# Optimization experiments

Measured on AMD Instinct MI355X. Metric: run time of the kernel, lower is better.

## Reference

```python
"""One inference step of a bidirectional diffusion / flow-matching backbone.

The trunk layer is a Conformer-style macaron: half-step SwiGLU FFN -> token-mixing block -> half-step SwiGLU FFN. Every sub-layer uses sandwich RMSNorm (pre and post) and adaLN modulation, where shift/scale/gate come from SiLU(cond) @ w_mod + b_mod. The token-mixing block follows the Griffin-style parallel merge. One combined input projection feeds all branches:
  branch A: bidirectional RWKV-7 time mixing (8 heads x 64). It has a data-dependent decay, a generalized delta-rule vector state update, one scan per direction with separate decay / in-context-rate parameters, and the two directions are summed.
  branch B: short gated convolution y = B * conv3(C * x_in), depthwise width 3, centred.
Each branch is projected to D_MODEL, the branches are merged by per-channel sigmoid gates, and one output projection follows.

Context tokens form an un-noised prefix that uses the same weights. They are modulated by c_ctx and read only context tokens. Latent RWKV scans start from the final context scan state of their own direction. The convolution treats context and latent as separate sequences; on latents it runs along grid rows (GRID_W columns).

Inputs:
  x_prompt   (BATCH, SEQ, D_MODEL)        context tokens of new requests
  x_sample   (DEC_BATCH, DEC_SEQ, D_MODEL) noisy latent tokens (grid rows = DEC_SEQ // GRID_W)
  c          (DEC_BATCH, D_MODEL)          conditioning vectors of the denoising requests
  state_rwkv (DEC_BATCH, DEPTH, 2, N_HEADS_RWKV, HEAD_SIZE, HEAD_SIZE) cached final context
             scan states [direction 0 = forward, 1 = backward], state[v_dim, k_dim]
  c_ctx      (D_MODEL,)                    learned context modulation vector
  ... layer weights (leading DEPTH axis)

Returns the tuple (y_prompt, y_sample, new_state_rwkv):
  y_prompt       (BATCH, SEQ, D_MODEL)
  y_sample       (DEC_BATCH, DEC_SEQ, D_MODEL)
  new_state_rwkv (BATCH, DEPTH, 2, N_HEADS_RWKV, HEAD_SIZE, HEAD_SIZE) final context scan states
"""
import jax, jax.numpy as jnp
from jax import lax
import numpy as np

D_MODEL = 1024
BATCH = 16
SEQ = 256
DEPTH = 1
DEC_BATCH = 2
DEC_SEQ = 2048

GRID_W = 64
HEAD_SIZE = 64
D_RWKV = D_MODEL // 2
N_HEADS_RWKV = D_RWKV // HEAD_SIZE
D_CONV = D_MODEL // 2
CONV_WIDTH = 3
LORA_DECAY = 64
LORA_ICLR = 64
D_FF = 2816
N_DIR = 2
N_MOD = 9
N_NORMS = 6
EPS_RMS = 1e-6
EPS_GN = 64e-5
HALF_STEP = 0.5
D_IN = 4 * D_RWKV + 3 * D_CONV + 2 * D_MODEL


def rms_norm(x, g):
    xf = x.astype(jnp.float32)
    y = xf * lax.rsqrt(jnp.mean(xf * xf, -1, keepdims=True) + EPS_RMS)
    return (y * g.astype(jnp.float32)).astype(x.dtype)


def modulate(h, shift, scale):
    return h * (1 + scale) + shift


def swiglu(h, w13, w2):
    gt, up = jnp.split(h @ w13, 2, -1)
    return (jax.nn.silu(gt) * up) @ w2


def token_shift(h, direction):
    if direction == 0:
        return jnp.pad(h[:, :-1], ((0, 0), (1, 0), (0, 0)))
    return jnp.pad(h[:, 1:], ((0, 0), (0, 1), (0, 0)))


def conv3_centred(u, w, b, axis):
    n = u.shape[axis]
    pad = [(0, 0)] * u.ndim
    pad[axis] = (1, 1)
    up = jnp.pad(u, pad)
    left = lax.slice_in_dim(up, 0, n, axis=axis)
    mid = lax.slice_in_dim(up, 1, n + 1, axis=axis)
    right = lax.slice_in_dim(up, 2, n + 2, axis=axis)
    return left * w[0] + mid * w[1] + right * w[2] + b


def rwkv7_scan(r, w, k, v, kk, a, s0, reverse):
    def step(S, inp):
        r_t, w_t, k_t, v_t, kk_t, a_t = inp
        sa = jnp.einsum('bhij,bhj->bhi', S, -kk_t)
        S = (S * w_t[:, :, None, :]
             + sa[..., None] * (kk_t * a_t)[:, :, None, :]
             + v_t[..., None] * k_t[:, :, None, :])
        return S, jnp.einsum('bhij,bhj->bhi', S, r_t)
    xs = tuple(jnp.moveaxis(t, 1, 0) for t in (r, w, k, v, kk, a))
    s_final, y = lax.scan(step, s0, xs, reverse=reverse)
    return jnp.moveaxis(y, 0, 1), s_final


def token_mixer(h, s0, p, latent):
    B, T, _ = h.shape
    H, N = N_HEADS_RWKV, HEAD_SIZE
    f32 = jnp.float32
    sizes = (D_RWKV,) * 4 + (D_CONV,) * 3 + (D_MODEL,) * 2
    idx = [int(i) for i in np.cumsum(sizes)[:-1]]
    r, k, v, g, cb, cc, xc, gate_a, gate_b = jnp.split(h @ p['w_in'], idx, -1)

    def heads(t):
        return t.astype(f32).reshape(B, T, H, N)
    r_h, k_h, v_h = heads(r), heads(k), heads(v)
    kk = k_h * p['k_k'].astype(f32).reshape(H, N)
    kk = kk * lax.rsqrt(jnp.sum(kk * kk, -1, keepdims=True) + 1e-12)
    k_a = p['k_a'].astype(f32).reshape(H, N)
    r_k = p['r_k'].astype(f32)
    mu = p['mu_shift']
    ys, finals, bonus = [], [], []
    for d in range(N_DIR):
        sh = token_shift(h, d) - h
        xw = h + mu[d, 0] * sh
        xa = h + mu[d, 1] * sh
        w_log = -jax.nn.softplus(-(p['decay_w0'][d] + jnp.tanh(xw @ p['decay_w1'][d]) @ p['decay_w2'][d]).astype(f32)) - 0.5
        decay = heads(jnp.exp(-jnp.exp(w_log)))
        a_d = heads(jax.nn.sigmoid((p['iclr_a0'][d] + (xa @ p['iclr_a1'][d]) @ p['iclr_a2'][d]).astype(f32)))
        k_d = k_h * (1 + (a_d - 1) * k_a)
        y_d, s_d = rwkv7_scan(r_h, decay, k_d, v_h, kk, a_d, s0[:, d].astype(f32), reverse=(d == 1))
        ys.append(y_d)
        finals.append(s_d)
        bonus.append(jnp.sum(r_h * k_d * r_k, -1, keepdims=True))
    y = ys[0] + ys[1]
    mean = jnp.mean(y, -1, keepdims=True)
    var = jnp.var(y, -1, keepdims=True)
    y = ((y - mean) * lax.rsqrt(var + EPS_GN)).reshape(B, T, D_RWKV)
    y = y * p['gn_gain'].astype(f32) + p['gn_bias'].astype(f32)
    y = y + ((bonus[0] + bonus[1]) * v_h).reshape(B, T, D_RWKV)
    y = y * jax.nn.sigmoid(g.astype(f32))
    y_a = y.astype(h.dtype) @ p['w_branch_a']
    new_state = jnp.stack(finals, 1)

    u = cc * xc
    if latent:
        rows = T // GRID_W
        conv = conv3_centred(u.reshape(B, rows, GRID_W, D_CONV), p['conv_w'], p['conv_b'], 2).reshape(B, T, D_CONV)
    else:
        conv = conv3_centred(u, p['conv_w'], p['conv_b'], 1)
    y_b = (cb * conv) @ p['w_branch_b']

    merged = jax.nn.sigmoid(gate_a) * y_a + jax.nn.sigmoid(gate_b) * y_b
    return merged @ p['w_out'], new_state


def trunk_layer(x, mod, s0, p, latent):
    m = jnp.split(mod, N_MOD, -1)
    gn = p['norm_g']
    h = modulate(rms_norm(x, gn[0]), m[0], m[1])
    x = x + HALF_STEP * m[2] * rms_norm(swiglu(h, p['ffn1_w13'], p['ffn1_w2']), gn[1])
    h = modulate(rms_norm(x, gn[2]), m[3], m[4])
    out, s_fin = token_mixer(h, s0, p, latent)
    x = x + m[5] * rms_norm(out, gn[3])
    h = modulate(rms_norm(x, gn[4]), m[6], m[7])
    x = x + HALF_STEP * m[8] * rms_norm(swiglu(h, p['ffn2_w13'], p['ffn2_w2']), gn[5])
    return x, s_fin


def setup_inputs(seed: int = 0) -> dict:
    key = jax.random.key(seed)
    ks = jax.random.split(key, 32)
    nrm = lambda k, shape, s: jax.random.normal(k, shape, jnp.float32) * s
    L, D = DEPTH, D_MODEL
    return {
        'x_prompt': nrm(ks[0], (BATCH, SEQ, D), 1.0),
        'x_sample': nrm(ks[1], (DEC_BATCH, DEC_SEQ, D), 1.0),
        'c': nrm(ks[2], (DEC_BATCH, D), 1.0),
        'state_rwkv': nrm(ks[3], (DEC_BATCH, L, N_DIR, N_HEADS_RWKV, HEAD_SIZE, HEAD_SIZE), 0.5),
        'c_ctx': nrm(ks[4], (D,), 1.0),
        'w_mod': nrm(ks[5], (L, D, N_MOD * D), 0.5 * D ** -0.5),
        'b_mod': nrm(ks[6], (L, N_MOD * D), 0.02),
        'norm_g': 1.0 + nrm(ks[7], (L, N_NORMS, D), 0.02),
        'ffn1_w13': nrm(ks[8], (L, D, 2 * D_FF), D ** -0.5),
        'ffn1_w2': nrm(ks[9], (L, D_FF, D), D_FF ** -0.5),
        'ffn2_w13': nrm(ks[10], (L, D, 2 * D_FF), D ** -0.5),
        'ffn2_w2': nrm(ks[11], (L, D_FF, D), D_FF ** -0.5),
        'w_in': nrm(ks[12], (L, D, D_IN), D ** -0.5),
        'mu_shift': jax.random.uniform(ks[13], (L, N_DIR, 2, D), jnp.float32),
        'decay_w0': 1.0 + nrm(ks[14], (L, N_DIR, D_RWKV), 0.5),
        'decay_w1': nrm(ks[15], (L, N_DIR, D, LORA_DECAY), 0.3 * D ** -0.5),
        'decay_w2': nrm(ks[16], (L, N_DIR, LORA_DECAY, D_RWKV), 0.3 * LORA_DECAY ** -0.5),
        'iclr_a0': nrm(ks[17], (L, N_DIR, D_RWKV), 0.3),
        'iclr_a1': nrm(ks[18], (L, N_DIR, D, LORA_ICLR), 0.3 * D ** -0.5),
        'iclr_a2': nrm(ks[19], (L, N_DIR, LORA_ICLR, D_RWKV), 0.3 * LORA_ICLR ** -0.5),
        'k_k': 0.85 + nrm(ks[20], (L, D_RWKV), 0.05),
        'k_a': 1.0 + nrm(ks[21], (L, D_RWKV), 0.05),
        'r_k': nrm(ks[22], (L, N_HEADS_RWKV, HEAD_SIZE), 0.1),
        'gn_gain': 1.0 + nrm(ks[23], (L, D_RWKV), 0.02),
        'gn_bias': nrm(ks[24], (L, D_RWKV), 0.02),
        'conv_w': nrm(ks[25], (L, CONV_WIDTH, D_CONV), CONV_WIDTH ** -0.5),
        'conv_b': nrm(ks[26], (L, D_CONV), 0.02),
        'w_branch_a': nrm(ks[27], (L, D_RWKV, D), D_RWKV ** -0.5),
        'w_branch_b': nrm(ks[28], (L, D_CONV, D), D_CONV ** -0.5),
        'w_out': nrm(ks[29], (L, D, D), D ** -0.5),
    }


def reference(x_prompt, x_sample, c, state_rwkv, c_ctx, w_mod, b_mod, norm_g,
              ffn1_w13, ffn1_w2, ffn2_w13, ffn2_w2, w_in, mu_shift,
              decay_w0, decay_w1, decay_w2, iclr_a0, iclr_a1, iclr_a2,
              k_k, k_a, r_k, gn_gain, gn_bias, conv_w, conv_b,
              w_branch_a, w_branch_b, w_out):
    y_prompt, y_sample = x_prompt, x_sample
    ctx_states = []
    for l in range(DEPTH):
        p = {
            'norm_g': norm_g[l], 'ffn1_w13': ffn1_w13[l], 'ffn1_w2': ffn1_w2[l],
            'ffn2_w13': ffn2_w13[l], 'ffn2_w2': ffn2_w2[l], 'w_in': w_in[l],
            'mu_shift': mu_shift[l], 'decay_w0': decay_w0[l], 'decay_w1': decay_w1[l],
            'decay_w2': decay_w2[l], 'iclr_a0': iclr_a0[l], 'iclr_a1': iclr_a1[l],
            'iclr_a2': iclr_a2[l], 'k_k': k_k[l], 'k_a': k_a[l], 'r_k': r_k[l],
            'gn_gain': gn_gain[l], 'gn_bias': gn_bias[l], 'conv_w': conv_w[l],
            'conv_b': conv_b[l], 'w_branch_a': w_branch_a[l], 'w_branch_b': w_branch_b[l],
            'w_out': w_out[l],
        }
        mod_ctx = (jax.nn.silu(c_ctx)[None] @ w_mod[l] + b_mod[l])[:, None, :]
        mod_lat = (jax.nn.silu(c) @ w_mod[l] + b_mod[l])[:, None, :]
        s0_ctx = jnp.zeros((y_prompt.shape[0], N_DIR, N_HEADS_RWKV, HEAD_SIZE, HEAD_SIZE), jnp.float32)
        y_prompt, s_ctx = trunk_layer(y_prompt, mod_ctx, s0_ctx, p, latent=False)
        ctx_states.append(s_ctx)
        y_sample, _ = trunk_layer(y_sample, mod_lat, state_rwkv[:, l], p, latent=True)
    new_state_rwkv = jnp.stack(ctx_states, 1)
    return (y_prompt, y_sample, new_state_rwkv)
```

## Files before the change

### kernel.hip

```cpp
#include <hip/hip_runtime.h>
#include <hip/hip_cooperative_groups.h>
#include <cstdio>
namespace cg = cooperative_groups;

typedef unsigned short bf16_t;
typedef short bf16x8 __attribute__((ext_vector_type(8)));
typedef float f32x4 __attribute__((ext_vector_type(4)));
typedef unsigned u32x4 __attribute__((ext_vector_type(4)));
typedef unsigned u32x2 __attribute__((ext_vector_type(2)));

constexpr int DM = 1024, NTOK = 8192, NCTX = 4096, DFF = 2816, NIN = 6144, ZLD = 6144, DR = 512;
constexpr int NTHREADS = 512;
#define REPEAT_MASK 0
constexpr int LDS_STAGE = 131072;
constexpr int LDS_BYTES = LDS_STAGE + 16;

constexpr size_t SZ_W13 = (size_t)5632 * 1024 * 2, SZ_W2 = (size_t)1024 * 2816 * 2;
constexpr size_t OFF_W13A = 0;
constexpr size_t OFF_W2A = OFF_W13A + SZ_W13;
constexpr size_t OFF_W13B = OFF_W2A + SZ_W2;
constexpr size_t OFF_W2B = OFF_W13B + SZ_W13;
constexpr size_t OFF_WIN = OFF_W2B + SZ_W2;
constexpr size_t OFF_WA = OFF_WIN + (size_t)6144 * 1024 * 2;
constexpr size_t OFF_WB = OFF_WA + (size_t)1024 * 512 * 2;
constexpr size_t OFF_WO = OFF_WB + (size_t)1024 * 512 * 2;
constexpr size_t OFF_L2 = OFF_WO + (size_t)1024 * 1024 * 2;
constexpr size_t OFF_MOD = OFF_L2 + (size_t)4 * 512 * 64 * 2;
constexpr size_t OFF_BONUS = OFF_MOD + (size_t)2 * 3 * 9216 * 4;
constexpr size_t OFF_H = OFF_BONUS + (size_t)2 * 8192 * 8 * 4;
constexpr size_t OFF_R1 = OFF_H + (size_t)8192 * 1024 * 2;
constexpr size_t OFF_R2 = OFF_R1 + (size_t)8192 * 6144 * 2;
constexpr size_t OFF_BAR = OFF_R2 + (size_t)72 * 1024 * 1024;
constexpr size_t WS_END = OFF_BAR + 16384;
constexpr size_t R2_KK = 0;
constexpr size_t R2_WD = R2_KK + (size_t)8192 * 512 * 2;
constexpr size_t R2_KD = R2_WD + (size_t)2 * 8192 * 512 * 4;
constexpr size_t R2_BB = R2_KD + (size_t)2 * 8192 * 512 * 2;
constexpr size_t R2_YA = 0;
constexpr size_t R2_YB = R2_YA + (size_t)8192 * 512 * 2;
constexpr size_t R2_GA = R2_YB + (size_t)8192 * 512 * 2;
constexpr size_t R2_GB = R2_GA + (size_t)8192 * 1024 * 2;

struct Params {
    const float* in[30];
    float* out;
    char* ws;
    int phase_lo, phase_hi;
};


typedef const __attribute__((address_space(4))) Params KParams;
__device__ __forceinline__ KParams* kargs() {
    KParams* k = (KParams*)__builtin_amdgcn_kernarg_segment_ptr();
    asm volatile("" : "+s"(k));
    return k;
}

__device__ __forceinline__ int tid_l() { int t = threadIdx.x; asm volatile("" : "+v"(t)); return t; }
__device__ __forceinline__ float bf2f(unsigned short u) { return __uint_as_float(((unsigned)u) << 16); }
__device__ __forceinline__ float bflo(unsigned u) { return __uint_as_float(u << 16); }
__device__ __forceinline__ float bfhi(unsigned u) { return __uint_as_float(u & 0xffff0000u); }
__device__ __forceinline__ unsigned pk_bf16(float lo, float hi) { unsigned r; asm("v_cvt_pk_bf16_f32 %0, %1, %2" : "=v"(r) : "v"(lo), "v"(hi)); return r; }
__device__ __forceinline__ void st_wt16(void* p, u32x4 v) { asm volatile("global_store_dwordx4 %0, %1, off sc1\n\ts_nop 1" :: "v"(p), "v"(v) : "memory"); }
__device__ __forceinline__ void st_wt16f_nc(void* p, f32x4 v) { asm volatile("global_store_dwordx4 %0, %1, off sc1\n\ts_nop 1" :: "v"(p), "v"(v)); }
__device__ __forceinline__ void st_wt8_nc(void* p, u32x2 v) { asm volatile("global_store_dwordx2 %0, %1, off sc1\n\ts_nop 1" :: "v"(p), "v"(v)); }
__device__ __forceinline__ __amdgpu_buffer_rsrc_t mk_rsrc(const void* p, unsigned bytes) {
    const unsigned long long a = (unsigned long long)p;
    const unsigned lo = __builtin_amdgcn_readfirstlane((unsigned)a), hi = __builtin_amdgcn_readfirstlane((unsigned)(a >> 32));
    return __builtin_amdgcn_make_buffer_rsrc((void*)(((unsigned long long)hi << 32) | lo), (short)0, (int)bytes, 0x00020000);
}
__device__ __forceinline__ void bst16(__amdgpu_buffer_rsrc_t r, unsigned byteoff, u32x4 v) { __builtin_amdgcn_raw_buffer_store_b128(v, r, byteoff, 0, 16); }
__device__ __forceinline__ void bst8(__amdgpu_buffer_rsrc_t r, unsigned byteoff, u32x2 v) { __builtin_amdgcn_raw_buffer_store_b64(v, r, byteoff, 0, 16); }
__device__ __forceinline__ float sigm(float x) { return __builtin_amdgcn_rcpf(1.0f + __expf(-x)); }
__device__ __forceinline__ float wave_sum(float v) {
#pragma unroll
    for (int o = 32; o > 0; o >>= 1) v += __shfl_xor(v, o);
    return v;
}
template <int CTRL> __device__ __forceinline__ float dppf(float x) {
    return __int_as_float(__builtin_amdgcn_update_dpp(0, __float_as_int(x), CTRL, 0xf, 0xf, true));
}
__device__ __forceinline__ float red16(float x) {
    x += dppf<0xB1>(x);
    x += dppf<0x4E>(x);
    x += dppf<0x141>(x);
    x += dppf<0x140>(x);
    return x;
}

__device__ __forceinline__ void conv_tile_w(char* wl, const float* __restrict__ src, int src_ld, int k0, int c0,
                                            bf16_t* __restrict__ dst, int dst_ld, int n0, const float* __restrict__ mu, int mode, const int lane) {
    float v[64];
    const float* s = src + (size_t)k0 * src_ld + c0 + lane;
#pragma unroll
    for (int i = 0; i < 64; ++i) v[i] = __builtin_nontemporal_load(s + (size_t)i * src_ld);
    if (mode) {
#pragma unroll
        for (int i = 0; i < 64; ++i) { const float m = mu[k0 + i]; v[i] *= (mode == 1) ? m : (1.0f - m); }
    }
#pragma unroll
    for (int q = 0; q < 8; ++q) {
        u32x4 o;
#pragma unroll
        for (int i = 0; i < 4; ++i) o[i] = pk_bf16(v[8 * q + 2 * i], v[8 * q + 2 * i + 1]);
        *(u32x4*)(wl + lane * 144 + q * 16) = o;
    }
    asm volatile("s_waitcnt lgkmcnt(0)" ::: "memory");
    const __amdgpu_buffer_rsrc_t drsrc = mk_rsrc(dst, 0x7fffffffu);
#pragma unroll
    for (int i = 0; i < 8; ++i) {
        const int id = i * 64 + lane, r = id >> 3, ch = id & 7;
        const u32x4 o = *(const u32x4*)(wl + r * 144 + ch * 16);
        bst16(drsrc, (unsigned)(((n0 + r) * dst_ld + k0 + ch * 8) * 2), o);
    }
    asm volatile("s_waitcnt lgkmcnt(0)" ::: "memory");
}

__device__ void phase_convert(char* shm) {
    KParams* kp = kargs();
    float* lds = (float*)shm;
    const int tid = tid_l(), lane = tid & 63, wave = __builtin_amdgcn_readfirstlane(tid >> 6);
    float* sc = lds;
    float* red = lds + 3072;
    char* wl = shm + 20480 + wave * (64 * 144);
    for (int i = tid; i < 3072; i += NTHREADS) {
        const int mi = i >> 10, k = i & 1023;
        const float cv = (mi == 0) ? kp->in[4][k] : kp->in[2][(mi - 1) * 1024 + k];
        sc[i] = cv * sigm(cv);
    }
    __syncthreads();
    float* modp = (float*)(kp->ws + OFF_MOD);
    for (int task = blockIdx.x; task < 288; task += gridDim.x) {
        const int kh = task / 144, cgp = task % 144, col = cgp * 64 + lane;
        const int kb = kh * 512 + wave * 64;
        const float* wm = kp->in[5] + (size_t)kb * 9216 + col;
        float a0 = 0.f, a1 = 0.f, a2 = 0.f;
#pragma unroll 16
        for (int i = 0; i < 64; ++i) {
            const float w = __builtin_nontemporal_load(wm + (size_t)i * 9216);
            a0 += sc[kb + i] * w; a1 += sc[1024 + kb + i] * w; a2 += sc[2048 + kb + i] * w;
        }
        red[(wave * 3 + 0) * 64 + lane] = a0; red[(wave * 3 + 1) * 64 + lane] = a1; red[(wave * 3 + 2) * 64 + lane] = a2;
        __syncthreads();
        if (tid < 192) {
            const int m = tid >> 6, cc = tid & 63;
            float s = kh == 0 ? kp->in[6][cgp * 64 + cc] : 0.f;
#pragma unroll
            for (int g = 0; g < 8; ++g) s += red[(g * 3 + m) * 64 + cc];
            modp[(kh * 3 + m) * 9216 + cgp * 64 + cc] = s;
        }
        __syncthreads();
    }
    constexpr int T_W13 = 88 * 16, T_W2 = 16 * 44, T_WIN = 88 * 16, T_LORA = 8 * 16, T_WAB = 16 * 8, T_WO = 16 * 16, T_L2 = 32;
    constexpr int TOTAL = 2 * T_W13 + 2 * T_W2 + T_WIN + T_LORA + 2 * T_WAB + T_WO + T_L2;
    for (int id0 = blockIdx.x * 8 + wave; id0 < TOTAL; id0 += gridDim.x * 8) {
        int id = id0;
        if (id < 2 * T_W13) {
            const int which = id / T_W13; id -= which * T_W13;
            const int nt = id >> 4, kt = id & 15, j = nt >> 2, w = nt & 3;
            const int c0 = (w < 2) ? (128 * j + 64 * w) : (2816 + 128 * j + 64 * (w - 2));
            conv_tile_w(wl, kp->in[which ? 10 : 8], 5632, kt * 64, c0, (bf16_t*)(kp->ws + (which ? OFF_W13B : OFF_W13A)), 1024, nt * 64, nullptr, 0, lane);
            continue;
        }
        id -= 2 * T_W13;
        if (id < 2 * T_W2) {
            const int which = id / T_W2; id -= which * T_W2;
// ... 205 lines not shown
        LDB(B1, 1, 1); STAGE(SB(1, 0), b3, voffB);
        BAR; WAIT_L(0); MMA(0, 1, At, B1); BAR;
        LDA(At, 1, 1); STAGE(SA(1, 0), a3, voffA);
        BAR; WAIT_L(0); MMA(1, 0, At, B0); BAR; SCHED;
        STAGE(SB(1, 1), b3 + hstepB, voffB);
        WAIT_V(6); BAR; MMA(1, 1, At, B1); BAR;
    }
    { const char* a1 = cA + (size_t)(nt - 1) * kstep;
      LDB(B0, 0, 0); LDA(At, 0, 0); STAGE(SA(1, 1), a1 + hstepA, voffA);
      BAR; WAIT_L(0); MMA(0, 0, At, B0); BAR;
      LDB(B1, 0, 1); BAR; WAIT_L(0); MMA(0, 1, At, B1); BAR;
      LDA(At, 0, 1); WAIT_V(4); BAR; WAIT_L(0); MMA(1, 0, At, B0); MMA(1, 1, At, B1); BAR; }
    { LDB(B0, 1, 0); LDA(At, 1, 0); WAIT_V(2); BAR; WAIT_L(0); MMA(0, 0, At, B0); BAR;
      LDB(B1, 1, 1); WAIT_V(0); BAR; WAIT_L(0); MMA(0, 1, At, B1); BAR;
      LDA(At, 1, 1); BAR; WAIT_L(0); MMA(1, 0, At, B0); MMA(1, 1, At, B1); BAR; }
    if (wr == 0) BAR;
#undef SA
#undef SB
#undef STAGE
#undef LDA
#undef LDB
#undef MMA
}

struct GemmJob {
    const bf16_t* A0; const bf16_t* A1; const bf16_t* Bt0; const bf16_t* Bt1;
    int lda, ldb, nN, nsplit, nt, kstride, mode, pad;
    void* o1; void* o2; const bf16_t* Z;
};
__device__ void phase_gemm(char* shm, const GemmJob& J) {
    const int tid = tid_l();
    const int wid = __builtin_amdgcn_readfirstlane(tid >> 6), wr = wid >> 2, wc = wid & 3;
    const int nM = 32, nN = J.nN, nMN = nM * nN;
    const int mode = J.mode;
    for (int u = blockIdx.x; u < nMN * J.nsplit; u += gridDim.x) {
        const int ks = u / nMN;
        int pm, pn; unit_map(u - ks * nMN, nM, nN, pm, pn);
        {
            const int sub = ks;
            f32x4 acc[2][2][4][2];
            const size_t koff = (size_t)ks * J.kstride;
            gemm_tile(shm, (ks ? J.A1 : J.A0) + koff, J.lda, (ks ? J.Bt1 : J.Bt0) + koff, J.ldb, pm * BM, pn * BM, J.nt, acc, tid);
            int lane_e = tid & 63; asm volatile("" : "+v"(lane_e));
            const int fr = lane_e & 15, fq = lane_e >> 4;
            const int NBJ = (mode == 0) ? 1 : 2;
            const int W8 = NBJ * 16;
            const int pitch = NBJ * 256 + 32;
            bf16_t* obase; int old_, col0;
            if (mode == 0)      { obase = (bf16_t*)J.o1; old_ = DFF; col0 = pn * 128; }
            else if (mode == 1) { obase = (bf16_t*)J.o1 + (size_t)ks * NTOK * DM; old_ = DM; col0 = pn * BM; }
            else if (mode == 2) { obase = (bf16_t*)J.o1; old_ = ZLD; col0 = pn * BM; }
            else                { obase = (bf16_t*)(sub ? J.o2 : J.o1); old_ = DM; col0 = pn * BM; }
            const bf16_t* Zg = J.Z + (sub ? 4608 : 3584);
            const __amdgpu_buffer_rsrc_t orsrc = mk_rsrc(obase, (unsigned)NTOK * (unsigned)old_ * 2u);
#pragma unroll
            for (int ai = 0; ai < 2; ++ai) {
#pragma unroll
                for (int m = 0; m < 4; ++m) {
                    const int rloc = wr * 64 + m * 16 + fr;
                    const int row = pm * BM + ai * HALF + rloc;
#pragma unroll
                    for (int n = 0; n < 2; ++n) {
                        if (mode == 0) {
                            const f32x4 g = acc[ai][0][m][n], up = acc[ai][1][m][n];
                            float o[4];
#pragma unroll
                            for (int j = 0; j < 4; ++j) o[j] = g[j] * sigm(g[j]) * up[j];
                            u32x2 v; v[0] = pk_bf16(o[0], o[1]); v[1] = pk_bf16(o[2], o[3]);
                            *(u32x2*)(shm + rloc * pitch + (wc * 32 + n * 16 + fq * 4) * 2) = v;
                        } else {
#pragma unroll
                            for (int bj = 0; bj < 2; ++bj) {
                                const int cl = bj * HALF + wc * 32 + n * 16 + fq * 4;
                                f32x4 a = acc[ai][bj][m][n];
                                if (mode == 3) {
                                    const u32x2 gz = *(const u32x2*)(Zg + (size_t)row * ZLD + col0 + cl);
                                    a[0] *= sigm(bflo(gz[0])); a[1] *= sigm(bfhi(gz[0])); a[2] *= sigm(bflo(gz[1])); a[3] *= sigm(bfhi(gz[1]));
                                }
                                u32x2 v; v[0] = pk_bf16(a[0], a[1]); v[1] = pk_bf16(a[2], a[3]);
                                *(u32x2*)(shm + rloc * pitch + cl * 2) = v;
                            }
                        }
                    }
                }
                __syncthreads();
                const int w8sh = (mode == 0) ? 4 : 5;
                for (int c = tid; c < 128 * W8; c += NTHREADS) {
                    const int r = c >> w8sh, cc = c & (W8 - 1);
                    const u32x4 v = *(const u32x4*)(shm + r * pitch + cc * 16);
                    bst16(orsrc, (unsigned)(((pm * BM + ai * HALF + r) * old_ + col0 + cc * 8) * 2), v);
                }
                __syncthreads();
            }
        }
    }
}

__device__ void phase_prep(char* shm) {
    KParams* kp = kargs();
    const int tid = tid_l(), lane = tid & 63, wave = tid >> 6, fr = lane & 15, fq = lane >> 4;
    float* wt = (float*)shm + wave * (16 * 68);
    const bf16_t* Z = (const bf16_t*)(kp->ws + OFF_R1);
    const bf16_t* L2T = (const bf16_t*)(kp->ws + OFF_L2);
    bf16_t* KK = (bf16_t*)(kp->ws + OFF_R2 + R2_KK);
    float* WD = (float*)(kp->ws + OFF_R2 + R2_WD);
    bf16_t* KD = (bf16_t*)(kp->ws + OFF_R2 + R2_KD);
    bf16_t* BB = (bf16_t*)(kp->ws + OFF_R2 + R2_BB);
    float* BONUS = (float*)(kp->ws + OFF_BONUS);
    const __amdgpu_buffer_rsrc_t wd_rs = mk_rsrc(WD, 2u * NTOK * DR * 4), kd_rs = mk_rsrc(KD, 2u * NTOK * DR * 2), bb_rs = mk_rsrc(BB, 2u * NTOK * DR * 2), kk_rs = mk_rsrc(KK, NTOK * DR * 2);
    for (int unit = blockIdx.x * 8 + wave; unit < 2048; unit += gridDim.x * 8) {
        const int hq = unit & 1, d = (unit >> 1) & 1, tg = unit >> 2;
        const int row = tg * 16 + fr;
        const bool lat = row >= NCTX;
        const int pos = lat ? ((row - NCTX) & 2047) : (row & 255);
        const int T = lat ? 2048 : 256;
        const bool valid = d == 0 ? (pos > 0) : (pos < T - 1);
        const int srow = valid ? (d == 0 ? row - 1 : row + 1) : row;
        bf16x8 Bz[2][2];
#pragma unroll
        for (int l = 0; l < 2; ++l)
#pragma unroll
            for (int ks = 0; ks < 2; ++ks) {
                const int k = ks * 32 + fq * 8;
                const u32x4 Pv = *(const u32x4*)(Z + (size_t)row * ZLD + 5632 + ((d * 2 + l) * 2 + 0) * 64 + k);
                u32x4 Qv = *(const u32x4*)(Z + (size_t)srow * ZLD + 5632 + ((d * 2 + l) * 2 + 1) * 64 + k);
                if (!valid) Qv = (u32x4){0u, 0u, 0u, 0u};
                u32x4 o;
#pragma unroll
                for (int i = 0; i < 4; ++i) {
                    float z0 = bflo(Pv[i]) + bflo(Qv[i]), z1 = bfhi(Pv[i]) + bfhi(Qv[i]);
                    if (l == 0) {
                        z0 = 1.0f - 2.0f * __builtin_amdgcn_rcpf(__expf(2.0f * z0) + 1.0f);
                        z1 = 1.0f - 2.0f * __builtin_amdgcn_rcpf(__expf(2.0f * z1) + 1.0f);
                    }
                    o[i] = pk_bf16(z0, z1);
                }
                Bz[l][ks] = __builtin_bit_cast(bf16x8, o);
            }
        for (int hh = hq * 4; hh < hq * 4 + 4; ++hh) {
            f32x4 accw[4], acca[4];
#pragma unroll
            for (int mt = 0; mt < 4; ++mt) {
                accw[mt] = (f32x4){0.f, 0.f, 0.f, 0.f}; acca[mt] = (f32x4){0.f, 0.f, 0.f, 0.f};
#pragma unroll
                for (int ks = 0; ks < 2; ++ks) {
                    const bf16x8 Aw = *(const bf16x8*)(L2T + ((size_t)(d * 2 + 0) * 512 + hh * 64 + mt * 16 + fr) * 64 + ks * 32 + fq * 8);
                    const bf16x8 Aa = *(const bf16x8*)(L2T + ((size_t)(d * 2 + 1) * 512 + hh * 64 + mt * 16 + fr) * 64 + ks * 32 + fq * 8);
                    accw[mt] = __builtin_amdgcn_mfma_f32_16x16x32_bf16(Aw, Bz[0][ks], accw[mt], 0, 0, 0);
                    acca[mt] = __builtin_amdgcn_mfma_f32_16x16x32_bf16(Aa, Bz[1][ks], acca[mt], 0, 0, 0);
                }
            }
            float ss = 0.f, bon = 0.f;
            f32x4 kkr[4], kd[4];
#pragma unroll
            for (int mt = 0; mt < 4; ++mt) {
                const int c = hh * 64 + mt * 16 + fq * 4;
                const f32x4 w0 = *(const f32x4*)(kp->in[14] + d * 512 + c), a0 = *(const f32x4*)(kp->in[17] + d * 512 + c);
                const f32x4 kkp = *(const f32x4*)(kp->in[20] + c), kap = *(const f32x4*)(kp->in[21] + c), rkp = *(const f32x4*)(kp->in[22] + c);
                const u32x2 kz = *(const u32x2*)(Z + (size_t)row * ZLD + 512 + c), rz = *(const u32x2*)(Z + (size_t)row * ZLD + c);
                const float kv[4] = {bflo(kz[0]), bfhi(kz[0]), bflo(kz[1]), bfhi(kz[1])};
                const float rv[4] = {bflo(rz[0]), bfhi(rz[0]), bflo(rz[1]), bfhi(rz[1])};
#pragma unroll
                for (int j = 0; j < 4; ++j) {
                    const float xw = accw[mt][j] + w0[j];
                    accw[mt][j] = __expf(-0.60653065971f * sigm(xw));
                    const float a = sigm(acca[mt][j] + a0[j]);
                    acca[mt][j] = a;
                    const float kr = kv[j] * kkp[j];
                    kkr[mt][j] = kr; ss += kr * kr;
                    const float kdd = kv[j] * (1.0f + (a - 1.0f) * kap[j]);
                    kd[mt][j] = kdd;
                    bon += rv[j] * kdd * rkp[j];
                }
            }
            ss += __shfl_xor(ss, 16); ss += __shfl_xor(ss, 32);
            bon += __shfl_xor(bon, 16); bon += __shfl_xor(bon, 32);
            const float inv = rsqrtf(ss + 1e-12f);
            const int row0 = tg * 16;
#pragma unroll
            for (int pass = 0; pass < 4; ++pass) {
                if (pass == 3 && d != 0) break;
#pragma unroll
                for (int mt = 0; mt < 4; ++mt) {
                    f32x4 val;
                    if (pass == 0) val = accw[mt];
                    else if (pass == 1) val = kd[mt];
                    else if (pass == 2) val = kkr[mt] * inv * acca[mt];
                    else val = kkr[mt] * inv;
                    *(f32x4*)(wt + fr * 68 + mt * 16 + fq * 4) = val;
                }
                asm volatile("s_waitcnt lgkmcnt(0)" ::: "memory");
#pragma unroll
                for (int i = 0; i < 4; ++i) {
                    const int id = i * 64 + lane, tk = id >> 4, c4 = (id & 15) * 4;
                    const f32x4 val = *(const f32x4*)(wt + tk * 68 + c4);
                    const size_t o = ((size_t)d * NTOK + row0 + tk) * DR + hh * 64 + c4;
                    if (pass == 0) bst16(wd_rs, (unsigned)(o * 4), __builtin_bit_cast(u32x4, val));
                    else {
                        u32x2 v; v[0] = pk_bf16(val[0], val[1]); v[1] = pk_bf16(val[2], val[3]);
                        if (pass == 1) bst8(kd_rs, (unsigned)(o * 2), v);
                        else if (pass == 2) bst8(bb_rs, (unsigned)(o * 2), v);
                        else bst8(kk_rs, (unsigned)(((row0 + tk) * DR + hh * 64 + c4) * 2), v);
                    }
                }
                asm volatile("s_waitcnt lgkmcnt(0)" ::: "memory");
            }
            if (fq == 0) BONUS[((size_t)d * NTOK + row) * 8 + hh] = bon;
        }
    }
}

constexpr int TC = 32, STEP_F = 352;
typedef float f32x2 __attribute__((ext_vector_type(2)));
constexpr int SCAN_IN_F = TC * STEP_F;
constexpr int SCAN_Y_OFF = 2 * SCAN_IN_F;
struct ChunkDesc { int base, T, d, h, rq, c, b; bool first, last; };
template <bool LAT> __device__ __forceinline__ ChunkDesc chunk_desc(int slot, int g) {
    ChunkDesc q;
    if (LAT) {
        const int chain = slot >> 2; q.rq = slot & 3; q.b = chain >> 4; q.h = (chain >> 1) & 7; q.d = chain & 1;
        q.T = 2048; q.base = NCTX + q.b * 2048; q.c = g; q.first = g == 0; q.last = false;
    } else {
        const int u = slot * 4 + (g >> 3), chain = u >> 1; q.rq = u & 1; q.b = chain >> 4; q.h = (chain >> 1) & 7; q.d = chain & 1;
        q.T = 256; q.base = q.b * 256; q.c = g & 7; q.first = q.c == 0; q.last = q.c == 7;
    }
    return q;
}
__device__ __forceinline__ void st4(float* dst, unsigned a, unsigned b) {
    *(f32x4*)dst = (f32x4){bflo(a), bfhi(a), bflo(b), bfhi(b)};
}
struct LReg { u32x4 r8, k8, kk8, b8, v8; f32x4 w0, w1; };

template <bool LAT> __device__ __forceinline__ void scan_pass(char* shm, const int tid, const int slot) {
    constexpr int NSW = 4, RPL = LAT ? 1 : 2, RB = NSW * 4 * RPL, NCH = LAT ? 64 : 32;
    KParams* kp = kargs();
    float* lds = (float*)shm;
    const int wave = __builtin_amdgcn_readfirstlane(tid >> 6), lane = tid & 63;
    const bf16_t* Z = (const bf16_t*)(kp->ws + OFF_R1);
    const bf16_t* KK = (const bf16_t*)(kp->ws + OFF_R2 + R2_KK);
    const float* WD = (const float*)(kp->ws + OFF_R2 + R2_WD);
    const bf16_t* KD = (const bf16_t*)(kp->ws + OFF_R2 + R2_KD);
    const bf16_t* BB = (const bf16_t*)(kp->ws + OFF_R2 + R2_BB);
    bf16_t* Y = (bf16_t*)(kp->ws + OFF_H);
    float* OST = kp->out + (size_t)NTOK * DM;
    const float* ST0 = kp->in[3];
    {
        if (wave >= 4) {
            const int lt = tid - 256, s = lt >> 3, cg8 = (lt & 7) * 8;
            constexpr int NV = TC * RB / 8;
            LReg R;
            auto ld_chunk = [&](int g) {
                const ChunkDesc q = chunk_desc<LAT>(slot, g);
                const int tt = q.c * TC + s, t = q.d ? q.T - 1 - tt : tt, row = q.base + t;
                const int ch = q.h * 64 + cg8;
                const size_t od = ((size_t)q.d * NTOK + row) * DR + ch;
                R.r8 = *(const u32x4*)(Z + (size_t)row * ZLD + ch);
                R.w0 = *(const f32x4*)(WD + od); R.w1 = *(const f32x4*)(WD + od + 4);
                R.k8 = *(const u32x4*)(KD + od);
                R.kk8 = *(const u32x4*)(KK + (size_t)row * DR + ch);
                R.b8 = *(const u32x4*)(BB + od);
                if (lt < NV) {
                    const int s2 = lt / (RB / 8), hf = lt % (RB / 8);
                    const int tt2 = q.c * TC + s2, t2 = q.d ? q.T - 1 - tt2 : tt2, row2 = q.base + t2;
                    R.v8 = *(const u32x4*)(Z + (size_t)row2 * ZLD + 1024 + q.h * 64 + q.rq * RB + hf * 8);
// ... 4 lines not shown
                if (g + 1 <= NCH - 1) {
                    float* buf = lds + ((g + 1) & 1) * SCAN_IN_F;
                    float* L = buf + s * STEP_F + cg8;
                    st4(L, R.r8[0], R.r8[1]); st4(L + 4, R.r8[2], R.r8[3]);
                    *(f32x4*)(L + 64) = R.w0; *(f32x4*)(L + 68) = R.w1;
                    st4(L + 128, R.k8[0], R.k8[1]); st4(L + 132, R.k8[2], R.k8[3]);
                    st4(L + 192, R.kk8[0], R.kk8[1]); st4(L + 196, R.kk8[2], R.kk8[3]);
                    st4(L + 256, R.b8[0], R.b8[1]); st4(L + 260, R.b8[2], R.b8[3]);
                    if (lt < NV) {
                        const int s2 = lt / (RB / 8), hf = lt % (RB / 8);
                        float* Lv = buf + s2 * STEP_F + 320 + hf * 8;
                        st4(Lv, R.v8[0], R.v8[1]); st4(Lv + 4, R.v8[2], R.v8[3]);
                    }
                }
                if (g + 2 <= NCH - 1) ld_chunk(g + 2);
                if (g >= 1) {
                    const ChunkDesc q = chunk_desc<LAT>(slot, g - 1);
                    const float* yb = lds + SCAN_Y_OFF + ((g - 1) & 1) * (TC * RB);
#pragma unroll
                    for (int i = lt; i < TC * RB / 2; i += 256) {
                        const int sy = i / (RB / 2), r2 = (i % (RB / 2)) * 2;
                        const int tt = q.c * TC + sy, t = q.d ? q.T - 1 - tt : tt, row = q.base + t;
                        const f32x2 yv = *(const f32x2*)(yb + sy * RB + r2);
                        *(unsigned*)(Y + ((size_t)q.d * NTOK + row) * DR + q.h * 64 + q.rq * RB + r2) = pk_bf16(yv[0], yv[1]);
                    }
                }
                __syncthreads();
            }
        } else if (wave < NSW) {
            const int rl = lane >> 4, qq = lane & 15;
            f32x2 Sa[RPL], Sb[RPL];
#pragma unroll
            for (int j = 0; j < RPL; ++j) { Sa[j] = (f32x2){0.f, 0.f}; Sb[j] = (f32x2){0.f, 0.f}; }
            __syncthreads();
            for (int g = 0; g <= NCH - 1; ++g) {
                const ChunkDesc q = chunk_desc<LAT>(slot, g);
                const float* buf = lds + (g & 1) * SCAN_IN_F;
                const int rloc = wave * RPL * 4 + rl;
                float* yb = lds + SCAN_Y_OFF + (g & 1) * (TC * RB) + rloc;
                if (q.first) {
#pragma unroll
                    for (int j = 0; j < RPL; ++j) {
                        if (LAT) {
                            const int irow = q.rq * RB + rloc + 4 * j;
                            const f32x4 s = *(const f32x4*)(ST0 + ((size_t)((q.b * 2 + q.d) * 8 + q.h) * 64 + irow) * 64 + qq * 4);
                            Sa[j] = (f32x2){s[0], s[1]}; Sb[j] = (f32x2){s[2], s[3]};
                        } else { Sa[j] = (f32x2){0.f, 0.f}; Sb[j] = (f32x2){0.f, 0.f}; }
                    }
                }
                const float* Lq = buf + qq * 4;
                const float* Lv = buf + 320 + rloc;
                f32x4 r4 = *(const f32x4*)(Lq), w4 = *(const f32x4*)(Lq + 64), k4 = *(const f32x4*)(Lq + 128), n4 = *(const f32x4*)(Lq + 192), b4 = *(const f32x4*)(Lq + 256);
                f32x4 r4n = *(const f32x4*)(Lq + STEP_F), w4n = *(const f32x4*)(Lq + STEP_F + 64), k4n = *(const f32x4*)(Lq + STEP_F + 128), n4n = *(const f32x4*)(Lq + STEP_F + 192), b4n = *(const f32x4*)(Lq + STEP_F + 256);
                float v[RPL], vn[RPL], yprev[RPL];
#pragma unroll
                for (int j = 0; j < RPL; ++j) { v[j] = Lv[4 * j]; vn[j] = Lv[STEP_F + 4 * j]; yprev[j] = 0.f; }
#pragma unroll
                for (int s = 0; s < TC; ++s) {
                    const int s2 = (s + 2 < TC) ? s + 2 : TC - 1;
                    const float* Ln = Lq + s2 * STEP_F;
                    const f32x4 r4m = *(const f32x4*)(Ln), w4m = *(const f32x4*)(Ln + 64), k4m = *(const f32x4*)(Ln + 128), n4m = *(const f32x4*)(Ln + 192), b4m = *(const f32x4*)(Ln + 256);
                    float vm[RPL];
#pragma unroll
                    for (int j = 0; j < RPL; ++j) vm[j] = Lv[s2 * STEP_F + 4 * j];
#pragma unroll
                    for (int j = 0; j < RPL; ++j) {
                        f32x2 pp = Sa[j] * (f32x2){n4[0], n4[1]};
                        pp = Sb[j] * (f32x2){n4[2], n4[3]} + pp;
                        float pd = pp[0] + pp[1];
                        const f32x2 vv = {v[j], v[j]};
                        f32x2 Ta = (f32x2){k4[0], k4[1]} * vv, Tb = (f32x2){k4[2], k4[3]} * vv;
                        Ta = Sa[j] * (f32x2){w4[0], w4[1]} + Ta; Tb = Sb[j] * (f32x2){w4[2], w4[3]} + Tb;
                        pd = red16(pd);
                        const float yr = red16(yprev[j]);
                        if (s > 0) yb[(s - 1) * RB + 4 * j] = yr;
                        const f32x2 np = {-pd, -pd};
                        Sa[j] = (f32x2){b4[0], b4[1]} * np + Ta; Sb[j] = (f32x2){b4[2], b4[3]} * np + Tb;
                        f32x2 yy = Sa[j] * (f32x2){r4[0], r4[1]};
                        yy = Sb[j] * (f32x2){r4[2], r4[3]} + yy;
                        yprev[j] = yy[0] + yy[1];
                    }
                    r4 = r4n; w4 = w4n; k4 = k4n; n4 = n4n; b4 = b4n;
                    r4n = r4m; w4n = w4m; k4n = k4m; n4n = n4m; b4n = b4m;
#pragma unroll
                    for (int j = 0; j < RPL; ++j) { v[j] = vn[j]; vn[j] = vm[j]; }
                }
#pragma unroll
                for (int j = 0; j < RPL; ++j) yb[(TC - 1) * RB + 4 * j] = red16(yprev[j]);
                if (!LAT && q.last) {
#pragma unroll
                    for (int j = 0; j < RPL; ++j) {
                        const int irow = q.rq * RB + rloc + 4 * j;
                        *(f32x4*)(OST + ((size_t)((q.b * 2 + q.d) * 8 + q.h) * 64 + irow) * 64 + qq * 4) = (f32x4){Sa[j][0], Sa[j][1], Sb[j][0], Sb[j][1]};
                    }
                }
                __syncthreads();
            }
            __syncthreads();
        } else {
            for (int g = -1; g <= NCH; ++g) __syncthreads();
        }
    }
}
__device__ void phase_scan(char* shm) {
    const int tid = tid_l();
    for (int slot = blockIdx.x; slot < 256; slot += gridDim.x) {
        if (slot < 128) scan_pass<true>(shm, tid, slot);
        else scan_pass<false>(shm, tid, slot - 128);
        __syncthreads();
    }
}

__device__ void phase_post() {
    KParams* kp = kargs();
    const int tid = tid_l(), lane = tid & 63, wave = tid >> 6;
    const bf16_t* Z = (const bf16_t*)(kp->ws + OFF_R1);
    const bf16_t* Y = (const bf16_t*)(kp->ws + OFF_H);
    const float* BONUS = (const float*)(kp->ws + OFF_BONUS);
    bf16_t* YA = (bf16_t*)(kp->ws + OFF_R2 + R2_YA);
    bf16_t* YB = (bf16_t*)(kp->ws + OFF_R2 + R2_YB);
    const int c = lane * 8, head = lane >> 3;
    const __amdgpu_buffer_rsrc_t ya_rs = mk_rsrc(YA, NTOK * DR * 2), yb_rs = mk_rsrc(YB, NTOK * DR * 2);
    for (int row = blockIdx.x * 8 + wave; row < NTOK; row += gridDim.x * 8) {
        const u32x4 y0 = *(const u32x4*)(Y + (size_t)row * DR + c), y1 = *(const u32x4*)(Y + ((size_t)NTOK + row) * DR + c);
        float y[8];
#pragma unroll
        for (int i = 0; i < 4; ++i) { y[2 * i] = bflo(y0[i]) + bflo(y1[i]); y[2 * i + 1] = bfhi(y0[i]) + bfhi(y1[i]); }
        float s = 0.f;
#pragma unroll
        for (int i = 0; i < 8; ++i) s += y[i];
        s += __shfl_xor(s, 1); s += __shfl_xor(s, 2); s += __shfl_xor(s, 4);
        const float mean = s * (1.0f / 64.0f);
        float vs = 0.f;
#pragma unroll
        for (int i = 0; i < 8; ++i) { y[i] -= mean; vs += y[i] * y[i]; }
        vs += __shfl_xor(vs, 1); vs += __shfl_xor(vs, 2); vs += __shfl_xor(vs, 4);
        const float rs = rsqrtf(vs * (1.0f / 64.0f) + 64e-5f);
        const float bon = BONUS[(size_t)row * 8 + head] + BONUS[((size_t)NTOK + row) * 8 + head];
        const u32x4 vz = *(const u32x4*)(Z + (size_t)row * ZLD + 1024 + c), gz = *(const u32x4*)(Z + (size_t)row * ZLD + 1536 + c);
        const f32x4 gn0 = *(const f32x4*)(kp->in[23] + c), gn1 = *(const f32x4*)(kp->in[23] + c + 4);
        const f32x4 gb0 = *(const f32x4*)(kp->in[24] + c), gb1 = *(const f32x4*)(kp->in[24] + c + 4);
        float o[8];
#pragma unroll
        for (int i = 0; i < 8; ++i) {
            const float vv = (i & 1) ? bfhi(vz[i >> 1]) : bflo(vz[i >> 1]);
            const float gg = (i & 1) ? bfhi(gz[i >> 1]) : bflo(gz[i >> 1]);
            const float gain = i < 4 ? gn0[i & 3] : gn1[i & 3], bias = i < 4 ? gb0[i & 3] : gb1[i & 3];
            o[i] = (y[i] * rs * gain + bias + bon * vv) * sigm(gg);
        }
        u32x4 ov;
#pragma unroll
        for (int i = 0; i < 4; ++i) ov[i] = pk_bf16(o[2 * i], o[2 * i + 1]);
        bst16(ya_rs, (unsigned)((row * DR + c) * 2), ov);
        const bool lat = row >= NCTX;
        const int pos = lat ? ((row - NCTX) & 63) : (row & 255);
        const int last = lat ? 63 : 255;
        const bool vl = pos > 0, vr = pos < last;
        const int rl = vl ? row - 1 : row, rr = vr ? row + 1 : row;
        const u32x4 ccm = *(const u32x4*)(Z + (size_t)row * ZLD + 2560 + c), xcm = *(const u32x4*)(Z + (size_t)row * ZLD + 3072 + c);
        const u32x4 ccl = *(const u32x4*)(Z + (size_t)rl * ZLD + 2560 + c), xcl = *(const u32x4*)(Z + (size_t)rl * ZLD + 3072 + c);
        const u32x4 ccr = *(const u32x4*)(Z + (size_t)rr * ZLD + 2560 + c), xcr = *(const u32x4*)(Z + (size_t)rr * ZLD + 3072 + c);
        const u32x4 cbz = *(const u32x4*)(Z + (size_t)row * ZLD + 2048 + c);
        const float fl = vl ? 1.f : 0.f, frr = vr ? 1.f : 0.f;
#pragma unroll
        for (int i = 0; i < 8; ++i) {
            const int w = i >> 1; const bool hi = i & 1;
            const float um = (hi ? bfhi(ccm[w]) : bflo(ccm[w])) * (hi ? bfhi(xcm[w]) : bflo(xcm[w]));
            const float ul = (hi ? bfhi(ccl[w]) : bflo(ccl[w])) * (hi ? bfhi(xcl[w]) : bflo(xcl[w])) * fl;
            const float ur = (hi ? bfhi(ccr[w]) : bflo(ccr[w])) * (hi ? bfhi(xcr[w]) : bflo(xcr[w])) * frr;
            const float cb = hi ? bfhi(cbz[w]) : bflo(cbz[w]);
            const float cv = ul * kp->in[25][c + i] + um * kp->in[25][512 + c + i] + ur * kp->in[25][1024 + c + i] + kp->in[26][c + i];
            o[i] = cb * cv;
        }
#pragma unroll
        for (int i = 0; i < 4; ++i) ov[i] = pk_bf16(o[2 * i], o[2 * i + 1]);
        bst16(yb_rs, (unsigned)((row * DR + c) * 2), ov);
    }
}

#define XB_TMO      128
#define XB_XCNT(j)  (256  + 64 * (j))
#define XB_XSUB(j)  (1280 + 64 * (j))
#define XB_XGEN(j)  (2304 + 64 * (j))
#define XB_TOP      3328
#define XB_TOPGEN   3392
#define XCD_BAR_WORDS 3456
#define XB_SPIN_CAP (1u << 18)
#define XLAS __attribute__((address_space(3)))
__device__ __forceinline__ unsigned xb_ld(unsigned* p)              { return __hip_atomic_load(p, __ATOMIC_RELAXED, __HIP_MEMORY_SCOPE_AGENT); }
__device__ __forceinline__ unsigned xb_add(unsigned* p, unsigned v) { return __hip_atomic_fetch_add(p, v, __ATOMIC_RELAXED, __HIP_MEMORY_SCOPE_AGENT); }
__device__ __forceinline__ unsigned xb_xcc_id() { return (unsigned)__builtin_amdgcn_s_getreg((3 << 11) | 20) & 0xFu; }
#define XB_SPIN(cond, bar) do { unsigned _sp = 0; while (cond) { __builtin_amdgcn_s_sleep(1); \
    if ((++_sp & 255u) == 0u) { if (xb_ld(&(bar)[XB_TMO])) break; if (_sp > XB_SPIN_CAP) { atomicAdd(&(bar)[XB_TMO], 1u); break; } } } } while (0)
struct XcdBarrier { unsigned* bar; unsigned x; volatile XLAS unsigned* st; };
__device__ __forceinline__ XcdBarrier xcd_barrier_post(unsigned* bar, volatile XLAS unsigned* st) {
    XcdBarrier b; b.bar = bar; b.x = xb_xcc_id(); b.st = st;
    if (threadIdx.x == 0) (void)xb_add(&bar[XB_XCNT(b.x)], 1u);
    return b;
}
__device__ __forceinline__ void xcd_barrier_complete(unsigned* bar, unsigned x, unsigned& nloc, unsigned& nx) {
    const unsigned G = gridDim.x * gridDim.y * gridDim.z;
    unsigned sum, cnt, mine, sp = 0u;
    for (;;) {
        sum = 0u; cnt = 0u; mine = 0u;
#pragma unroll
        for (unsigned j = 0; j < 16; ++j) { const unsigned c = xb_ld(&bar[XB_XCNT(j)]); sum += c; cnt += (c > 0u) ? 1u : 0u; mine = (j == x) ? c : mine; }
        if (sum == G) break;
        __builtin_amdgcn_s_sleep(1);
        if ((++sp & 255u) == 0u) { if (xb_ld(&bar[XB_TMO])) break; if (sp > XB_SPIN_CAP) { atomicAdd(&bar[XB_TMO], 1u); break; } }
    }
    nloc = mine > 0u ? mine : 1u; nx = cnt > 0u ? cnt : 1u;
}
__device__ __forceinline__ void xcd_barrier(const XcdBarrier& b) {
    asm volatile("s_waitcnt vmcnt(0)" ::: "memory");
    __syncthreads();
    if (threadIdx.x == 0) {
        unsigned* bar = b.bar;
        __builtin_amdgcn_s_waitcnt(0);
        unsigned nloc = b.st[0], nx = b.st[1];
        if (nloc == 0u) { xcd_barrier_complete(bar, b.x, nloc, nx); b.st[0] = nloc; b.st[1] = nx; }
        const unsigned old = xb_add(&bar[XB_XSUB(b.x)], 1u);
        const unsigned gen = old / nloc;
        if (old + 1u == (gen + 1u) * nloc) {
            __builtin_amdgcn_fence(__ATOMIC_RELEASE, "agent");
            asm volatile("s_waitcnt vmcnt(0)" ::: "memory");
            const unsigned og = xb_add(&bar[XB_TOP], 1u);
            const unsigned tg = og / nx;
            if (og + 1u == (tg + 1u) * nx) xb_add(&bar[XB_TOPGEN], 1u);
            else XB_SPIN(xb_ld(&bar[XB_TOPGEN]) == tg, bar);
// ... 85 lines not shown
```

Baseline: 855.5 us.

## Revert buffer stores to global stores and batch scan output reductions

Result: faster. 835.8 us (-2.3%).

```diff
diff --git a/kernel.hip b/kernel.hip
--- a/kernel.hip
+++ b/kernel.hip
@@ -64,13 +64,6 @@
 __device__ __forceinline__ void st_wt16(void* p, u32x4 v) { asm volatile("global_store_dwordx4 %0, %1, off sc1\n\ts_nop 1" :: "v"(p), "v"(v) : "memory"); }
 __device__ __forceinline__ void st_wt16f_nc(void* p, f32x4 v) { asm volatile("global_store_dwordx4 %0, %1, off sc1\n\ts_nop 1" :: "v"(p), "v"(v)); }
 __device__ __forceinline__ void st_wt8_nc(void* p, u32x2 v) { asm volatile("global_store_dwordx2 %0, %1, off sc1\n\ts_nop 1" :: "v"(p), "v"(v)); }
-__device__ __forceinline__ __amdgpu_buffer_rsrc_t mk_rsrc(const void* p, unsigned bytes) {
-    const unsigned long long a = (unsigned long long)p;
-    const unsigned lo = __builtin_amdgcn_readfirstlane((unsigned)a), hi = __builtin_amdgcn_readfirstlane((unsigned)(a >> 32));
-    return __builtin_amdgcn_make_buffer_rsrc((void*)(((unsigned long long)hi << 32) | lo), (short)0, (int)bytes, 0x00020000);
-}
-__device__ __forceinline__ void bst16(__amdgpu_buffer_rsrc_t r, unsigned byteoff, u32x4 v) { __builtin_amdgcn_raw_buffer_store_b128(v, r, byteoff, 0, 16); }
-__device__ __forceinline__ void bst8(__amdgpu_buffer_rsrc_t r, unsigned byteoff, u32x2 v) { __builtin_amdgcn_raw_buffer_store_b64(v, r, byteoff, 0, 16); }
 __device__ __forceinline__ float sigm(float x) { return __builtin_amdgcn_rcpf(1.0f + __expf(-x)); }
 __device__ __forceinline__ float wave_sum(float v) {
 #pragma unroll
@@ -106,12 +99,11 @@
         *(u32x4*)(wl + lane * 144 + q * 16) = o;
     }
     asm volatile("s_waitcnt lgkmcnt(0)" ::: "memory");
-    const __amdgpu_buffer_rsrc_t drsrc = mk_rsrc(dst, 0x7fffffffu);
 #pragma unroll
     for (int i = 0; i < 8; ++i) {
         const int id = i * 64 + lane, r = id >> 3, ch = id & 7;
         const u32x4 o = *(const u32x4*)(wl + r * 144 + ch * 16);
-        bst16(drsrc, (unsigned)(((n0 + r) * dst_ld + k0 + ch * 8) * 2), o);
+        st_wt16(dst + (size_t)(n0 + r) * dst_ld + k0 + ch * 8, o);
     }
     asm volatile("s_waitcnt lgkmcnt(0)" ::: "memory");
 }
@@ -423,7 +415,6 @@
             else if (mode == 2) { obase = (bf16_t*)J.o1; old_ = ZLD; col0 = pn * BM; }
             else                { obase = (bf16_t*)(sub ? J.o2 : J.o1); old_ = DM; col0 = pn * BM; }
             const bf16_t* Zg = J.Z + (sub ? 4608 : 3584);
-            const __amdgpu_buffer_rsrc_t orsrc = mk_rsrc(obase, (unsigned)NTOK * (unsigned)old_ * 2u);
 #pragma unroll
             for (int ai = 0; ai < 2; ++ai) {
 #pragma unroll
@@ -459,7 +450,7 @@
                 for (int c = tid; c < 128 * W8; c += NTHREADS) {
                     const int r = c >> w8sh, cc = c & (W8 - 1);
                     const u32x4 v = *(const u32x4*)(shm + r * pitch + cc * 16);
-                    bst16(orsrc, (unsigned)(((pm * BM + ai * HALF + r) * old_ + col0 + cc * 8) * 2), v);
+                    st_wt16(obase + (size_t)(pm * BM + ai * HALF + r) * old_ + col0 + cc * 8, v);
                 }
                 __syncthreads();
             }
@@ -478,7 +469,6 @@
     bf16_t* KD = (bf16_t*)(kp->ws + OFF_R2 + R2_KD);
     bf16_t* BB = (bf16_t*)(kp->ws + OFF_R2 + R2_BB);
     float* BONUS = (float*)(kp->ws + OFF_BONUS);
-    const __amdgpu_buffer_rsrc_t wd_rs = mk_rsrc(WD, 2u * NTOK * DR * 4), kd_rs = mk_rsrc(KD, 2u * NTOK * DR * 2), bb_rs = mk_rsrc(BB, 2u * NTOK * DR * 2), kk_rs = mk_rsrc(KK, NTOK * DR * 2);
     for (int unit = blockIdx.x * 8 + wave; unit < 2048; unit += gridDim.x * 8) {
         const int hq = unit & 1, d = (unit >> 1) & 1, tg = unit >> 2;
         const int row = tg * 16 + fr;
@@ -566,12 +556,12 @@
                     const int id = i * 64 + lane, tk = id >> 4, c4 = (id & 15) * 4;
                     const f32x4 val = *(const f32x4*)(wt + tk * 68 + c4);
                     const size_t o = ((size_t)d * NTOK + row0 + tk) * DR + hh * 64 + c4;
-                    if (pass == 0) bst16(wd_rs, (unsigned)(o * 4), __builtin_bit_cast(u32x4, val));
+                    if (pass == 0) *(f32x4*)(WD + o) = val;
                     else {
                         u32x2 v; v[0] = pk_bf16(val[0], val[1]); v[1] = pk_bf16(val[2], val[3]);
-                        if (pass == 1) bst8(kd_rs, (unsigned)(o * 2), v);
-                        else if (pass == 2) bst8(bb_rs, (unsigned)(o * 2), v);
-                        else bst8(kk_rs, (unsigned)(((row0 + tk) * DR + hh * 64 + c4) * 2), v);
+                        if (pass == 1) *(u32x2*)(KD + o) = v;
+                        else if (pass == 2) *(u32x2*)(BB + o) = v;
+                        else *(u32x2*)(KK + (size_t)(row0 + tk) * DR + hh * 64 + c4) = v;
                     }
                 }
                 asm volatile("s_waitcnt lgkmcnt(0)" ::: "memory");
@@ -581,6 +571,17 @@
     }
 }
 
+__device__ __forceinline__ float red16x4(float p0, float p1, float p2, float p3, const bool b0, const bool b1) {
+    const float own01 = b0 ? p1 : p0, snd01 = b0 ? p0 : p1;
+    const float own23 = b0 ? p3 : p2, snd23 = b0 ? p2 : p3;
+    const float r01 = own01 + dppf<0xB1>(snd01);
+    const float r23 = own23 + dppf<0xB1>(snd23);
+    const float own = b1 ? r23 : r01, snd = b1 ? r01 : r23;
+    float r = own + dppf<0x4E>(snd);
+    r += dppf<0x124>(r);
+    r += dppf<0x128>(r);
+    return r;
+}
 constexpr int TC = 32, STEP_F = 352;
 typedef float f32x2 __attribute__((ext_vector_type(2)));
 constexpr int SCAN_IN_F = TC * STEP_F;
@@ -691,9 +692,11 @@
                 const float* Lv = buf + 320 + rloc;
                 f32x4 r4 = *(const f32x4*)(Lq), w4 = *(const f32x4*)(Lq + 64), k4 = *(const f32x4*)(Lq + 128), n4 = *(const f32x4*)(Lq + 192), b4 = *(const f32x4*)(Lq + 256);
                 f32x4 r4n = *(const f32x4*)(Lq + STEP_F), w4n = *(const f32x4*)(Lq + STEP_F + 64), k4n = *(const f32x4*)(Lq + STEP_F + 128), n4n = *(const f32x4*)(Lq + STEP_F + 192), b4n = *(const f32x4*)(Lq + STEP_F + 256);
-                float v[RPL], vn[RPL], yprev[RPL];
-#pragma unroll
-                for (int j = 0; j < RPL; ++j) { v[j] = Lv[4 * j]; vn[j] = Lv[STEP_F + 4 * j]; yprev[j] = 0.f; }
+                float v[RPL], vn[RPL], yp[RPL][4];
+                const bool qb0 = (qq & 1) != 0, qb1 = (qq & 2) != 0;
+                float* ybq = yb + (qq & 3) * RB;
+#pragma unroll
+                for (int j = 0; j < RPL; ++j) { v[j] = Lv[4 * j]; vn[j] = Lv[STEP_F + 4 * j]; }
 #pragma unroll
                 for (int s = 0; s < TC; ++s) {
                     const int s2 = (s + 2 < TC) ? s + 2 : TC - 1;
@@ -711,21 +714,18 @@
                         f32x2 Ta = (f32x2){k4[0], k4[1]} * vv, Tb = (f32x2){k4[2], k4[3]} * vv;
                         Ta = Sa[j] * (f32x2){w4[0], w4[1]} + Ta; Tb = Sb[j] * (f32x2){w4[2], w4[3]} + Tb;
                         pd = red16(pd);
-                        const float yr = red16(yprev[j]);
-                        if (s > 0) yb[(s - 1) * RB + 4 * j] = yr;
                         const f32x2 np = {-pd, -pd};
                         Sa[j] = (f32x2){b4[0], b4[1]} * np + Ta; Sb[j] = (f32x2){b4[2], b4[3]} * np + Tb;
                         f32x2 yy = Sa[j] * (f32x2){r4[0], r4[1]};
                         yy = Sb[j] * (f32x2){r4[2], r4[3]} + yy;
-                        yprev[j] = yy[0] + yy[1];
+                        yp[j][s & 3] = yy[0] + yy[1];
+                        if ((s & 3) == 3) ybq[(s - 3) * RB + 4 * j] = red16x4(yp[j][0], yp[j][1], yp[j][2], yp[j][3], qb0, qb1);
                     }
                     r4 = r4n; w4 = w4n; k4 = k4n; n4 = n4n; b4 = b4n;
                     r4n = r4m; w4n = w4m; k4n = k4m; n4n = n4m; b4n = b4m;
 #pragma unroll
                     for (int j = 0; j < RPL; ++j) { v[j] = vn[j]; vn[j] = vm[j]; }
                 }
-#pragma unroll
-                for (int j = 0; j < RPL; ++j) yb[(TC - 1) * RB + 4 * j] = red16(yprev[j]);
                 if (!LAT && q.last) {
 #pragma unroll
                     for (int j = 0; j < RPL; ++j) {
@@ -759,7 +759,6 @@
     bf16_t* YA = (bf16_t*)(kp->ws + OFF_R2 + R2_YA);
     bf16_t* YB = (bf16_t*)(kp->ws + OFF_R2 + R2_YB);
     const int c = lane * 8, head = lane >> 3;
-    const __amdgpu_buffer_rsrc_t ya_rs = mk_rsrc(YA, NTOK * DR * 2), yb_rs = mk_rsrc(YB, NTOK * DR * 2);
     for (int row = blockIdx.x * 8 + wave; row < NTOK; row += gridDim.x * 8) {
         const u32x4 y0 = *(const u32x4*)(Y + (size_t)row * DR + c), y1 = *(const u32x4*)(Y + ((size_t)NTOK + row) * DR + c);
         float y[8];
@@ -790,7 +789,7 @@
         u32x4 ov;
 #pragma unroll
         for (int i = 0; i < 4; ++i) ov[i] = pk_bf16(o[2 * i], o[2 * i + 1]);
-        bst16(ya_rs, (unsigned)((row * DR + c) * 2), ov);
+        *(u32x4*)(YA + (size_t)row * DR + c) = ov;
         const bool lat = row >= NCTX;
         const int pos = lat ? ((row - NCTX) & 63) : (row & 255);
         const int last = lat ? 63 : 255;
@@ -813,7 +812,7 @@
         }
 #pragma unroll
         for (int i = 0; i < 4; ++i) ov[i] = pk_bf16(o[2 * i], o[2 * i + 1]);
-        bst16(yb_rs, (unsigned)((row * DR + c) * 2), ov);
+        *(u32x4*)(YB + (size_t)row * DR + c) = ov;
     }
 }
 
```
